# Optimization experiments

Measured on AMD Instinct MI355X. Metric: run time of the kernel, lower is better.

The kernel has to match this reference:

```python
import jax, jax.numpy as jnp
from jax import lax
import numpy as np

D_MODEL = 2048
BATCH = 4
SEQ = 4096
DEPTH = 1

MLSTM_HEADS = 4
MLSTM_DK = 256
MLSTM_DV = 256
MLSTM_CONV = 4
MLSTM_CHUNK = 64
RWKV_HEADS = 16
RWKV_HEAD = 64
RWKV_WIDTH = RWKV_HEADS * RWKV_HEAD
W_LORA = 96
A_LORA = 96
G_LORA = 256
PEER_HEADS = 8
N_KEYS = 128
N_EXPERTS = N_KEYS * N_KEYS
PEER_TOPK = 16
D_KEY = 256
EXPERT_BLOCK = 128
RMS_EPS = 1e-6
GN_EPS = 64e-5
L2_EPS = 1e-12

MLSTM_QK = MLSTM_HEADS * MLSTM_DK
MLSTM_V = MLSTM_HEADS * MLSTM_DV
MLSTM_COLS = 2 * MLSTM_QK + 2 * MLSTM_V + 2 * MLSTM_HEADS
RWKV_COLS = 3 * RWKV_WIDTH + W_LORA + A_LORA + G_LORA
GATE_COLS = 2 * D_MODEL
D_IN = MLSTM_COLS + RWKV_COLS + GATE_COLS


def rms_norm(x, gain):
    xf = x.astype(jnp.float32)
    y = xf * lax.rsqrt(jnp.mean(xf * xf, axis=-1, keepdims=True) + RMS_EPS)
    return (y * gain.astype(jnp.float32)).astype(x.dtype)


def split_columns(p, sizes):
    offsets = np.cumsum(np.array(sizes))[:-1].tolist()
    return jnp.split(p, offsets, axis=-1)


def token_shift(p):
    return jnp.pad(p, ((0, 0), (1, 0), (0, 0)))[:, :-1]


def causal_depthwise_conv(p, w):
    K, C = w.shape
    return lax.conv_general_dilated(
        p, w[:, None, :].astype(p.dtype), window_strides=(1,), padding=[(K - 1, 0)],
        dimension_numbers=('NWC', 'WIO', 'NWC'), feature_group_count=C)


def mlstm_chunkwise(q, k, v, ig, lf):
    B, H, T, DK = q.shape
    DV = v.shape[-1]
    L = MLSTM_CHUNK
    NC = T // L
    q = q * DK ** -0.5
    causal = jnp.tril(jnp.ones((L, L), dtype=bool))

    def chunks(t):
        return jnp.moveaxis(t.reshape(B, H, NC, L, *t.shape[3:]), 2, 0)

    def step(carry, xs):
        C, n, m = carry
        qc, kc, vc, igc, lfc = xs
        b = jnp.cumsum(lfc, axis=-1)
        dmat = b[..., :, None] - b[..., None, :] + igc[..., None, :]
        dmat = jnp.where(causal, dmat, -jnp.inf)
        inter = b + m[..., None]
        m_t = jnp.maximum(inter, jnp.max(dmat, axis=-1))
        s = jnp.einsum('bhtd,bhsd->bhts', qc, kc) * jnp.exp(dmat - m_t[..., None])
        w_inter = jnp.exp(inter - m_t)
        num = (jnp.einsum('bhts,bhsv->bhtv', s, vc)
               + w_inter[..., None] * jnp.einsum('bhtd,bhdv->bhtv', qc, C))
        den = jnp.sum(s, axis=-1) + w_inter * jnp.einsum('bhtd,bhd->bht', qc, n)
        h = num / jnp.maximum(jnp.abs(den), jnp.exp(-m_t))[..., None]
        g_end = b[..., -1:] - b + igc
        m_new = jnp.maximum(b[..., -1] + m, jnp.max(g_end, axis=-1))
        decay = jnp.exp(b[..., -1] + m - m_new)
        ws = jnp.exp(g_end - m_new[..., None])
        C_new = decay[..., None, None] * C + jnp.einsum('bhsd,bhsv->bhdv', kc * ws[..., None], vc)
        n_new = decay[..., None] * n + jnp.einsum('bhsd,bhs->bhd', kc, ws)
        return (C_new, n_new, m_new), h

    init = (jnp.zeros((B, H, DK, DV), jnp.float32),
            jnp.zeros((B, H, DK), jnp.float32),
            jnp.zeros((B, H), jnp.float32))
    _, h = lax.scan(step, init, tuple(chunks(t) for t in (q, k, v, ig, lf)))
    return jnp.moveaxis(h, 0, 2).reshape(B, H, T, DV)


def mlstm_branch(p, conv_w, b_i, b_f):
    B, T, _ = p.shape
    qk, v, o, i_pre, f_pre = split_columns(p, (2 * MLSTM_QK, MLSTM_V, MLSTM_V, MLSTM_HEADS, MLSTM_HEADS))
    qk = jax.nn.silu(causal_depthwise_conv(qk, conv_w))
    q, k = jnp.split(qk, 2, axis=-1)

    def heads(t):
        return t.reshape(B, T, MLSTM_HEADS, -1).transpose(0, 2, 1, 3).astype(jnp.float32)

    ig = (i_pre + b_i).astype(jnp.float32).transpose(0, 2, 1)
    lf = jax.nn.log_sigmoid((f_pre + b_f).astype(jnp.float32)).transpose(0, 2, 1)
    h = mlstm_chunkwise(heads(q), heads(k), heads(v), ig, lf)
    h = h.transpose(0, 2, 1, 3).reshape(B, T, MLSTM_V).astype(p.dtype)
    return jax.nn.sigmoid(o) * h


def wkv7_scan(r, decay, k, v, aa, bb):
    B, T, H, N = r.shape
    xs = tuple(jnp.moveaxis(t, 1, 0) for t in (r, decay, k, v, aa, bb))

    def step(S, inp):
        r_t, w_t, k_t, v_t, a_t, b_t = inp
        sa = jnp.einsum('bhvk,bhk->bhv', S, a_t)
        S = (S * w_t[:, :, None, :] + sa[..., None] * b_t[:, :, None, :]
             + v_t[..., None] * k_t[:, :, None, :])
        return S, jnp.einsum('bhvk,bhk->bhv', S, r_t)

    _, y = lax.scan(step, jnp.zeros((B, H, N, N), jnp.float32), xs)
    return jnp.moveaxis(y, 0, 1)


def rwkv7_branch(p, mu, w0, w2, a0, a2, g2, k_k, k_a, r_k, ln_w, ln_b):
    B, T, _ = p.shape
    p = p + (token_shift(p) - p) * mu
    r, k, v, wl, al, gl = split_columns(p, (RWKV_WIDTH, RWKV_WIDTH, RWKV_WIDTH, W_LORA, A_LORA, G_LORA))
    w = -jax.nn.softplus(-(w0 + jnp.tanh(wl) @ w2).astype(jnp.float32)) - 0.5
    decay = jnp.exp(-jnp.exp(w))
    a = jax.nn.sigmoid((a0 + al @ a2).astype(jnp.float32))
    g = jax.nn.sigmoid(gl) @ g2

    def heads(t):
        return t.astype(jnp.float32).reshape(B, T, RWKV_HEADS, RWKV_HEAD)

    kk = heads(k * k_k)
    kk = kk / jnp.maximum(jnp.sqrt(jnp.sum(kk * kk, axis=-1, keepdims=True)), L2_EPS)
    k = k.astype(jnp.float32) * (1.0 + (a - 1.0) * k_a)
    rh, kh, vh = heads(r), heads(k), heads(v)
    y = wkv7_scan(rh, heads(decay), kh, vh, -kk, kk * heads(a))
    mean = jnp.mean(y, axis=-1, keepdims=True)
    var = jnp.mean(jnp.square(y - mean), axis=-1, keepdims=True)
    y = ((y - mean) * lax.rsqrt(var + GN_EPS)).reshape(B, T, RWKV_WIDTH)
    y = y * ln_w.astype(jnp.float32) + ln_b.astype(jnp.float32)
    bonus = jnp.sum(rh * kh * r_k.astype(jnp.float32), axis=-1, keepdims=True) * vh
    y = y + bonus.reshape(B, T, RWKV_WIDTH)
    return y.astype(p.dtype) * g


def peer_ffn(xn, w_query, sub_keys, expert_u, expert_v):
    B, T, D = xn.shape
    NT = B * T
    xt = xn.reshape(NT, D)
    q = (xt @ w_query).reshape(NT, PEER_HEADS, 2, D_KEY // 2).astype(jnp.float32)
    s = jnp.einsum('nhpd,pkd->nhpk', q, sub_keys.astype(jnp.float32))
    v1, i1 = lax.top_k(s[:, :, 0], PEER_TOPK)
    v2, i2 = lax.top_k(s[:, :, 1], PEER_TOPK)
    cand = (v1[..., :, None] + v2[..., None, :]).reshape(NT, PEER_HEADS, PEER_TOPK * PEER_TOPK)
    best, ci = lax.top_k(cand, PEER_TOPK)
    e1 = jnp.take_along_axis(i1, ci // PEER_TOPK, axis=-1)
    e2 = jnp.take_along_axis(i2, ci % PEER_TOPK, axis=-1)
    idx = e1 * N_KEYS + e2
    gate = jax.nn.softmax(best, axis=-1)
    NB = NT // EXPERT_BLOCK
    HK = PEER_HEADS * PEER_TOPK
    xb = xt.reshape(NB, EXPERT_BLOCK, D)
    ib = idx.reshape(NB, EXPERT_BLOCK, HK)
    gb = gate.reshape(NB, EXPERT_BLOCK, HK)

    def block(args):
        xc, ic, gc = args
        act = jax.nn.gelu(jnp.einsum('cd,ced->ce', xc, expert_u[ic]), approximate=False)
        return jnp.einsum('ce,ced->cd', (gc * act).astype(xc.dtype), expert_v[ic])

    return lax.map(block, (xb, ib, gb)).reshape(B, T, D)


def setup_inputs(seed: int = 0) -> dict:
    key = jax.random.key(seed)
    ks = jax.random.split(key, 32)
    L = DEPTH

    def nrm(k, shape, scale):
        return jax.random.normal(k, shape, jnp.float32) * scale

    return {
        "x": nrm(ks[0], (BATCH, SEQ, D_MODEL), 1.0),
        "norm_mix_gain": 1.0 + nrm(ks[1], (L, D_MODEL), 0.05),
        "w_in": nrm(ks[2], (L, D_MODEL, D_IN), D_MODEL ** -0.5),
        "mlstm_conv": nrm(ks[3], (L, MLSTM_CONV, 2 * MLSTM_QK), MLSTM_CONV ** -0.5),
        "mlstm_b_i": nrm(ks[4], (L, MLSTM_HEADS), 0.1),
        "mlstm_b_f": jnp.linspace(3.0, 6.0, MLSTM_HEADS, dtype=jnp.float32)[None] + nrm(ks[5], (L, MLSTM_HEADS), 0.1),
        "rwkv_mu": jax.random.uniform(ks[6], (L, RWKV_COLS), jnp.float32),
        "rwkv_w0": nrm(ks[7], (L, RWKV_WIDTH), 0.5),
        "rwkv_w2": nrm(ks[8], (L, W_LORA, RWKV_WIDTH), W_LORA ** -0.5),
        "rwkv_a0": nrm(ks[9], (L, RWKV_WIDTH), 0.1),
        "rwkv_a2": nrm(ks[10], (L, A_LORA, RWKV_WIDTH), A_LORA ** -0.5),
        "rwkv_g2": nrm(ks[11], (L, G_LORA, RWKV_WIDTH), G_LORA ** -0.5),
        "rwkv_k_k": 0.85 + nrm(ks[12], (L, RWKV_WIDTH), 0.1),
        "rwkv_k_a": 1.0 + nrm(ks[13], (L, RWKV_WIDTH), 0.1),
        "rwkv_r_k": nrm(ks[14], (L, RWKV_HEADS, RWKV_HEAD), 0.1),
        "rwkv_ln_w": 1.0 + nrm(ks[15], (L, RWKV_WIDTH), 0.05),
        "rwkv_ln_b": nrm(ks[16], (L, RWKV_WIDTH), 0.01),
        "proj_mlstm": nrm(ks[17], (L, MLSTM_V, D_MODEL), MLSTM_V ** -0.5),
        "proj_rwkv": nrm(ks[18], (L, RWKV_WIDTH, D_MODEL), RWKV_WIDTH ** -0.5),
        "w_out": nrm(ks[19], (L, D_MODEL, D_MODEL), D_MODEL ** -0.5),
        "norm_ffn_gain": 1.0 + nrm(ks[20], (L, D_MODEL), 0.05),
        "peer_w_query": nrm(ks[21], (L, D_MODEL, PEER_HEADS * D_KEY), D_MODEL ** -0.5),
        "peer_sub_keys": nrm(ks[22], (L, 2, N_KEYS, D_KEY // 2), (D_KEY // 2) ** -0.5),
        "peer_u": nrm(ks[23], (L, N_EXPERTS, D_MODEL), D_MODEL ** -0.5),
        "peer_v": nrm(ks[24], (L, N_EXPERTS, D_MODEL), 0.5 * PEER_HEADS ** -0.5),
        "norm_final_gain": 1.0 + nrm(ks[25], (D_MODEL,), 0.05),
    }


def reference(x, norm_mix_gain, w_in, mlstm_conv, mlstm_b_i, mlstm_b_f, rwkv_mu, rwkv_w0, rwkv_w2,
              rwkv_a0, rwkv_a2, rwkv_g2, rwkv_k_k, rwkv_k_a, rwkv_r_k, rwkv_ln_w, rwkv_ln_b,
              proj_mlstm, proj_rwkv, w_out, norm_ffn_gain, peer_w_query, peer_sub_keys,
              peer_u, peer_v, norm_final_gain):
    h = x
    for l in range(DEPTH):
        xn = rms_norm(h, norm_mix_gain[l])
        p = xn @ w_in[l]
        p_m, p_r, p_g = split_columns(p, (MLSTM_COLS, RWKV_COLS, GATE_COLS))
        y_m = mlstm_branch(p_m, mlstm_conv[l], mlstm_b_i[l], mlstm_b_f[l])
        y_r = rwkv7_branch(p_r, rwkv_mu[l], rwkv_w0[l], rwkv_w2[l], rwkv_a0[l], rwkv_a2[l],
                           rwkv_g2[l], rwkv_k_k[l], rwkv_k_a[l], rwkv_r_k[l], rwkv_ln_w[l], rwkv_ln_b[l])
        g_m, g_r = jnp.split(jax.nn.sigmoid(p_g), 2, axis=-1)
        mixed = g_m * (y_m @ proj_mlstm[l]) + g_r * (y_r @ proj_rwkv[l])
        h = h + mixed @ w_out[l]
        h = h + peer_ffn(rms_norm(h, norm_ffn_gain[l]), peer_w_query[l], peer_sub_keys[l],
                         peer_u[l], peer_v[l])
    return rms_norm(h, norm_final_gain)
```

## Files before the change

kernel.hip:

```cpp
#include <hip/hip_runtime.h>
#include <hip/hip_cooperative_groups.h>
#include <cstdio>
namespace cg = cooperative_groups;

#define LAS __attribute__((address_space(3)))
typedef unsigned short bf16_t;
typedef short bf16x8 __attribute__((ext_vector_type(8)));
typedef float f32x4 __attribute__((ext_vector_type(4)));
typedef unsigned u32x4 __attribute__((ext_vector_type(4)));
typedef unsigned u32x2 __attribute__((ext_vector_type(2)));

constexpr int NT = 16384, SEQ = 4096, DM = 2048;
constexpr int LDPM = 4096, LDPR = 3584, LDPG = 4096, N1 = 11776;
constexpr size_t MiB = 1024ull * 1024ull;
constexpr size_t OFF_PM = 0, OFF_PR = 128 * MiB, OFF_PG = 240 * MiB, OFF_XN = 368 * MiB, OFF_WINT = 432 * MiB, OFF_WTS = 478 * MiB;
constexpr size_t OFF_PMT = OFF_WTS, OFF_PRT = OFF_WTS + 4 * MiB, OFF_WOT = OFF_WTS + 8 * MiB, OFF_WQT = OFF_WTS + 16 * MiB, OFF_WAT = OFF_WTS + 24 * MiB,
                 OFF_G2T = OFF_WTS + 25 * MiB, OFF_SUBK = OFF_WTS + 25 * MiB + 512 * 1024, WS_NEED = OFF_WTS + 26 * MiB;
constexpr size_t OFF_QC = OFF_XN, OFF_KC = OFF_XN + 32 * MiB, OFF_YR = OFF_WINT, OFF_Q = OFF_XN, OFF_XN2 = OFF_PR, OFF_PU = OFF_PM, OFF_PV = OFF_PM + 2048, OFF_SUBBAR = OFF_SUBK + 192 * 1024,
                 OFF_SCU = OFF_SUBK + 64 * 1024, OFF_SCV = OFF_SCU + 64 * 1024;
constexpr size_t DO_WLOG = 0, DO_AG = 32 * MiB, DO_GG = 64 * MiB, DO_ALORA = 96 * MiB, DO_GB = 112 * MiB, DO_GA = DO_GB + 256 * 1024, DO_GW = DO_GA + 256 * 1024;
constexpr int LDS_BYTES = 150528;

struct KP {
    const float *x, *g_mix, *w_in, *conv_w, *b_i, *b_f, *mu, *w0, *w2, *a0, *a2, *g2, *k_k, *k_a, *r_k, *ln_w, *ln_b, *proj_m, *proj_r, *w_out, *g_ffn,
        *w_query, *sub_keys, *peer_u, *peer_v, *g_final;
    float* out; unsigned char* ws;
};

typedef __bf16 bf16x2_t __attribute__((ext_vector_type(2)));
typedef float f32x2_t __attribute__((ext_vector_type(2)));
__device__ __forceinline__ unsigned cvt_pk_bf16(float lo, float hi) { f32x2_t v = {lo, hi}; bf16x2_t b = __builtin_convertvector(v, bf16x2_t); return __builtin_bit_cast(unsigned, b); }
__device__ __forceinline__ bf16_t f2bf(float f) { return (bf16_t)(cvt_pk_bf16(f, 0.f) & 0xffffu); }
__device__ __forceinline__ float bf2f(bf16_t h) { return __uint_as_float((unsigned)h << 16); }
__device__ __forceinline__ float bflo(unsigned u) { return __uint_as_float(u << 16); }
__device__ __forceinline__ float bfhi(unsigned u) { return __uint_as_float(u & 0xffff0000u); }
__device__ __forceinline__ float sigm(float x) { return __builtin_amdgcn_rcpf(1.f + __expf(-x)); }
template <int CTRL> __device__ __forceinline__ float dppf(float v) { return __builtin_bit_cast(float, __builtin_amdgcn_update_dpp(0, __builtin_bit_cast(int, v), CTRL, 0xF, 0xF, true)); }
template <int CTRL> __device__ __forceinline__ unsigned dppu(unsigned v) { return (unsigned)__builtin_amdgcn_update_dpp(0, (int)v, CTRL, 0xF, 0xF, true); }
__device__ __forceinline__ float red4(float v) { v += dppf<0xB1>(v); v += dppf<0x4E>(v); return v; }
__device__ __forceinline__ float red8(float v) { v = red4(v); v += dppf<0x141>(v); return v; }
__device__ __forceinline__ float red16(float v) { v = red8(v); v += dppf<0x140>(v); return v; }
__device__ __forceinline__ float rlane(float v, int l) { return __builtin_bit_cast(float, __builtin_amdgcn_readlane(__builtin_bit_cast(int, v), l)); }
__device__ __forceinline__ float wave_sum(float v) { v = red16(v); return rlane(v, 0) + rlane(v, 16) + rlane(v, 32) + rlane(v, 48); }
__device__ __forceinline__ unsigned wave_max_u32(unsigned v) {
    v = max(v, dppu<0xB1>(v)); v = max(v, dppu<0x4E>(v)); v = max(v, dppu<0x141>(v)); v = max(v, dppu<0x140>(v));
    unsigned a = (unsigned)__builtin_amdgcn_readlane((int)v, 0), b = (unsigned)__builtin_amdgcn_readlane((int)v, 16), c = (unsigned)__builtin_amdgcn_readlane((int)v, 32), d = (unsigned)__builtin_amdgcn_readlane((int)v, 48);
    return max(max(a, b), max(c, d));
}
__device__ __forceinline__ unsigned ordf(float f) { unsigned u = __float_as_uint(f); return (u & 0x80000000u) ? ~u : (u | 0x80000000u); }
__device__ __forceinline__ float unordf(unsigned k) { return __uint_as_float((k & 0x80000000u) ? (k ^ 0x80000000u) : ~k); }

__device__ __forceinline__ int tid_l() { int t = threadIdx.x; asm volatile("" : "+v"(t)); return t; }
template <class T> __device__ __forceinline__ T* lp(T* q) { asm volatile("" : "+s"(q)); return q; }
namespace pg8 {
constexpr int BM = 256, BK = 64, HALF = 128, HTB = HALF * BK * 2, STAGE_BYTES = 8 * HTB, NXCD = 8, WGM = 8;
__device__ __forceinline__ int lds_byte(int r, int c) { const int st = (r >> 4) * 2 + (c >> 5), rr = r & 15, cc = c & 31, ob = rr * 64 + cc * 2; return st * 1024 + (ob ^ (((ob >> 9) & 1) << 5)); }
__device__ __forceinline__ void stage_rc(int b, int& R, int& C) { const int st = b / 1024, sb = b % 1024, swz = sb ^ (((sb >> 9) & 1) << 5); R = (st >> 1) * 16 + swz / 64; C = (st & 1) * 32 + (swz % 64) / 2; }
__device__ __forceinline__ int perm32(int rho) { const int n = rho >> 4, i = rho & 15; return 8 * (i >> 2) + 4 * n + (i & 3); }
struct Unit { int pm, pn; };
struct Gemm { const bf16_t* A; const bf16_t* Bt; int M, N, K, lda, ldb; };
struct StaticOrder {
    int nM, nN, nwg, G, c;
    __device__ void init(int M, int N, int G_, int c_) { nM = M / BM; nN = N / BM; nwg = nM * nN; G = G_; c = c_; }
    __device__ bool next(int i, Unit& u) const {
        const long L = (long)i * G + c; if (L >= nwg) return false;
        int wgid = (int)L; { const int q = nwg / NXCD, r = nwg % NXCD, xcd = wgid % NXCD, off = wgid / NXCD; wgid = (xcd < r ? xcd * (q + 1) : r * (q + 1) + (xcd - r) * q) + off; }
        const int nig = WGM * nN, gid = wgid / nig, fm = gid * WGM, gsz = (nM - fm) < WGM ? (nM - fm) : WGM;
        u.pm = fm + ((wgid % nig) % gsz); u.pn = (wgid % nig) / gsz; return true;
    }
};

__device__ __forceinline__ void store8(bf16_t* p, f32x4 v0, f32x4 v1) {
    u32x4 w; w.x = cvt_pk_bf16(v0[0], v0[1]); w.y = cvt_pk_bf16(v0[2], v0[3]); w.z = cvt_pk_bf16(v1[0], v1[1]); w.w = cvt_pk_bf16(v1[2], v1[3]); *(u32x4*)p = w;
}
__device__ __forceinline__ void load8(const bf16_t* p, f32x4& v0, f32x4& v1) {
    const u32x4 w = *(const u32x4*)p; v0 = (f32x4){bflo(w.x), bfhi(w.x), bflo(w.y), bfhi(w.y)}; v1 = (f32x4){bflo(w.z), bfhi(w.z), bflo(w.w), bfhi(w.w)};
}

template <int mode> struct Epi {
    static constexpr bool PERM = true;
    unsigned char* ws; unsigned char* dob; const float* x; const float* w0; const float* a0;
    __device__ __forceinline__ void operator()(const f32x4 (&acc)[2][2][4][2], const Unit& u, int wr, int wc, int fr, int fq) const {
        const int row0 = u.pm * BM + wr * 64 + fr, cb = u.pn * BM + wc * 32 + 8 * fq;
#pragma unroll
        for (int ai = 0; ai < 2; ++ai)
#pragma unroll
            for (int m = 0; m < 4; ++m) {
                const size_t row = (size_t)(row0 + ai * HALF + m * 16);
#pragma unroll
                for (int bj = 0; bj < 2; ++bj) {
                    const int col = cb + bj * HALF;
                    f32x4 v0 = acc[ai][bj][m][0], v1 = acc[ai][bj][m][1];
                    if (mode == 0) {
                        if (col < 4096) store8((bf16_t*)(ws + OFF_PM) + row * LDPM + col, v0, v1);
                        else if (col < 7680) store8((bf16_t*)(ws + OFF_PR) + row * LDPR + (col - 4096), v0, v1);
                        else {
#pragma unroll
                            for (int j = 0; j < 4; ++j) { v0[j] = sigm(v0[j]); v1[j] = sigm(v1[j]); }
                            store8((bf16_t*)(ws + OFF_PG) + row * LDPG + (col - 7680), v0, v1);
                        }
                    } else if (mode == 1) {
                        if (col < 1024) {
                            const f32x4 b0 = *(const f32x4*)(w0 + col), b1 = *(const f32x4*)(w0 + col + 4);
#pragma unroll
// ... 105 lines not shown
            for (int b = 0; b < 2; ++b)
#pragma unroll
                for (int m = 0; m < 4; ++m)
#pragma unroll
                    for (int n = 0; n < 2; ++n) acc[a][b][m][n] = (f32x4){0.f, 0.f, 0.f, 0.f};
        cur = nxt; cA = nA; cB = nB; ++ui;
    }
    PG8_WAIT_V(0);
    if (wr == 0) PG8_BAR;
    PG8_BAR;
#undef PG8_SA
#undef PG8_SB
#undef PG8_STAGE
#undef PG8_LDA
#undef PG8_LDB
#undef PG8_MMA
#undef PG8_WAIT_V
#undef PG8_WAIT_L
#undef PG8_BAR
#undef PG8_SCHED
}
}

__device__ __forceinline__ void rmsnorm_rows(const float* src, const float* gain, bf16_t* dst, int gw, int nw, int lane) {
    for (int row = gw; row < NT; row += nw) {
        const f32x4* s = (const f32x4*)(src + (size_t)row * DM);
        f32x4 v[8]; float ss = 0.f;
#pragma unroll
        for (int i = 0; i < 8; ++i) { v[i] = s[i * 64 + lane]; ss += v[i][0] * v[i][0] + v[i][1] * v[i][1] + v[i][2] * v[i][2] + v[i][3] * v[i][3]; }
        ss = wave_sum(ss);
        const float r = rsqrtf(ss * (1.f / DM) + 1e-6f);
        u32x2* d = (u32x2*)(dst + (size_t)row * DM);
#pragma unroll
        for (int i = 0; i < 8; ++i) { const f32x4 gg = ((const f32x4*)gain)[i * 64 + lane]; u32x2 o; o.x = cvt_pk_bf16(v[i][0] * r * gg[0], v[i][1] * r * gg[1]); o.y = cvt_pk_bf16(v[i][2] * r * gg[2], v[i][3] * r * gg[3]); d[i * 64 + lane] = o; }
    }
}

__device__ __forceinline__ void tr_tile(const float* src, int ld, int c0, int nvalid, int k0, bf16_t* dst, int ldd, int r0, int kd0, LAS float* tile) {
    const int tid = tid_l();
#pragma unroll
    for (int i = 0; i < 2; ++i) {
        const int k = (tid >> 4) + 32 * i, c4 = (tid & 15) * 4;
        f32x4 v = (f32x4){0.f, 0.f, 0.f, 0.f};
        if (c4 < nvalid) v = *(const f32x4*)(src + (size_t)(k0 + k) * ld + c0 + c4);
        tile[k * 65 + c4] = v[0]; tile[k * 65 + c4 + 1] = v[1]; tile[k * 65 + c4 + 2] = v[2]; tile[k * 65 + c4 + 3] = v[3];
    }
    __syncthreads();
    {
        const int c = tid >> 3, k8 = (tid & 7) * 8;
        float f[8];
#pragma unroll
        for (int j = 0; j < 8; ++j) f[j] = tile[(k8 + j) * 65 + c];
        u32x4 w; w.x = cvt_pk_bf16(f[0], f[1]); w.y = cvt_pk_bf16(f[2], f[3]); w.z = cvt_pk_bf16(f[4], f[5]); w.w = cvt_pk_bf16(f[6], f[7]);
        *(u32x4*)(dst + (size_t)(r0 + c) * ldd + kd0 + k8) = w;
    }
    __syncthreads();
}

__device__ void phase_prep(const KP& p, LAS unsigned char* lds) {
    const int tid = tid_l(), lane = tid & 63, G = gridDim.x, bid = blockIdx.x;
    unsigned char* ws = p.ws;
    rmsnorm_rows(p.x, p.g_mix, (bf16_t*)(ws + OFF_XN), bid * 8 + (tid >> 6), G * 8, lane);
    LAS float* tile = (LAS float*)lds;
    for (int j = bid; j < 8960; j += G) {
        if (j < 5888) {
            const int rt = j >> 5, kt = j & 31; int c0, nv = 64;
            if (rt < 64) c0 = 64 * rt; else if (rt < 119) c0 = 4104 + 64 * (rt - 64); else if (rt == 119) { c0 = 4096; nv = 8; } else c0 = 7624 + 64 * (rt - 120);
            tr_tile(p.w_in, 11720, c0, nv, kt * 64, (bf16_t*)(ws + OFF_WINT), 2048, rt * 64, kt * 64, tile);
        } else if (j < 6400) { const int q = j - 5888, rt = q >> 4, kt = q & 15; tr_tile(p.proj_m, 2048, rt * 64, 64, kt * 64, (bf16_t*)(ws + OFF_PMT), 1024, rt * 64, kt * 64, tile); }
        else if (j < 6912) { const int q = j - 6400, rt = q >> 4, kt = q & 15; tr_tile(p.proj_r, 2048, rt * 64, 64, kt * 64, (bf16_t*)(ws + OFF_PRT), 1024, rt * 64, kt * 64, tile); }
        else if (j < 7936) { const int q = j - 6912, rt = q >> 5, kt = q & 31; tr_tile(p.w_out, 2048, rt * 64, 64, kt * 64, (bf16_t*)(ws + OFF_WOT), 2048, rt * 64, kt * 64, tile); }
        else { const int q = j - 7936, rt = q >> 5, kt = q & 31; tr_tile(p.w_query, 2048, rt * 64, 64, kt * 64, (bf16_t*)(ws + OFF_WQT), 2048, rt * 64, kt * 64, tile); }
    }
    const int gt = bid * 512 + tid, gn = G * 512;
    bf16_t* WAT = (bf16_t*)(ws + OFF_WAT);
    for (int i = gt; i < 2048 * 256; i += gn) { const int r = i >> 8, k = i & 255; float v = 0.f;
        if (r < 1024) { if (k < 96) v = p.w2[k * 1024 + r]; } else { if (k >= 96 && k < 192) v = p.a2[(k - 96) * 1024 + (r - 1024)]; }
        WAT[i] = f2bf(v); }
    bf16_t* G2T = (bf16_t*)(ws + OFF_G2T);
    for (int i = gt; i < 1024 * 256; i += gn) { const int r = i >> 8, k = i & 255; G2T[i] = f2bf(p.g2[k * 1024 + r]); }
    bf16_t* SK = (bf16_t*)(ws + OFF_SUBK);
    for (int i = gt; i < 2 * 128 * 128; i += gn) SK[i] = f2bf(p.sub_keys[i]);
    if (gt == 0) *(unsigned*)(ws + OFF_SUBBAR) = 0u;
}

__device__ __forceinline__ float bfel(const u32x4& w, int e) { const unsigned u = w[e >> 1]; return (e & 1) ? bfhi(u) : bflo(u); }
__device__ void phase_lora_prep(const KP& p) {
    const bf16_t* PR = (const bf16_t*)(p.ws + OFF_PR);
    bf16_t* AL = (bf16_t*)((unsigned char*)p.out + DO_ALORA);
    const int gt = blockIdx.x * 512 + threadIdx.x, gn = gridDim.x * 512;
    for (int i = gt; i < NT * 64; i += gn) {
        const int tok = i >> 6, g = i & 63;
        u32x4 o = (u32x4){0u, 0u, 0u, 0u};
        if (g < 24 || g >= 32) {
            const int sc = (g < 24) ? (3072 + 8 * g) : (3264 + 8 * (g - 32));
            const u32x4 cu = *(const u32x4*)(PR + (size_t)tok * LDPR + sc);
            u32x4 pv = (u32x4){0u, 0u, 0u, 0u};
            if ((tok & (SEQ - 1)) != 0) pv = *(const u32x4*)(PR + (size_t)(tok - 1) * LDPR + sc);
            const f32x4 m0 = *(const f32x4*)(p.mu + sc), m1 = *(const f32x4*)(p.mu + sc + 4);
            float f[8];
#pragma unroll
            for (int q = 0; q < 4; ++q) {
                const float c0 = bflo(cu[q]), c1 = bfhi(cu[q]), p0 = bflo(pv[q]), p1 = bfhi(pv[q]);
                const float mm0 = (q < 2) ? m0[2 * q] : m1[2 * q - 4], mm1 = (q < 2) ? m0[2 * q + 1] : m1[2 * q - 3];
                f[2 * q] = c0 + (p0 - c0) * mm0; f[2 * q + 1] = c1 + (p1 - c1) * mm1;
            }
            if (g < 12) {
#pragma unroll
                for (int q = 0; q < 8; ++q) f[q] = tanhf(f[q]);
            } else if (g >= 32) {
#pragma unroll
                for (int q = 0; q < 8; ++q) f[q] = sigm(f[q]);
            }
            o.x = cvt_pk_bf16(f[0], f[1]); o.y = cvt_pk_bf16(f[2], f[3]); o.z = cvt_pk_bf16(f[4], f[5]); o.w = cvt_pk_bf16(f[6], f[7]);
        }
        *(u32x4*)(AL + (size_t)tok * 512 + 8 * g) = o;
    }
    {
        const bf16_t* PM = (const bf16_t*)(p.ws + OFF_PM);
        bf16_t* QC = (bf16_t*)(p.ws + OFF_QC); bf16_t* KC = (bf16_t*)(p.ws + OFF_KC);
        for (int i = gt; i < (NT / 8) * 256; i += gn) {
            const int tb = i >> 8, col = (i & 255) * 8; const int tok0 = tb * 8, t0 = tok0 & (SEQ - 1);
            f32x4 cw[4][2];
#pragma unroll
            for (int j = 0; j < 4; ++j) { cw[j][0] = *(const f32x4*)(p.conv_w + j * 2048 + col); cw[j][1] = *(const f32x4*)(p.conv_w + j * 2048 + col + 4); }
            u32x4 raw[11];
#pragma unroll
            for (int q = 0; q < 11; ++q) { const bool neg = (t0 - 3 + q) < 0; u32x4 v = *(const u32x4*)(PM + (size_t)(tok0 + (neg ? 0 : q - 3)) * LDPM + col); if (neg) v = (u32x4){0u, 0u, 0u, 0u}; raw[q] = v; }
            const float scl = (col < 1024) ? 0.0625f : 1.f;
            bf16_t* dst = (col < 1024) ? (QC + (size_t)tok0 * 1024 + col) : (KC + (size_t)tok0 * 1024 + (col - 1024));
#pragma unroll
            for (int r = 0; r < 8; ++r) {
                float o[8];
#pragma unroll
                for (int e = 0; e < 8; ++e) {
                    const float c0 = (e < 4) ? cw[0][0][e] : cw[0][1][e - 4], c1 = (e < 4) ? cw[1][0][e] : cw[1][1][e - 4], c2 = (e < 4) ? cw[2][0][e] : cw[2][1][e - 4], c3 = (e < 4) ? cw[3][0][e] : cw[3][1][e - 4];
                    float sv = c0 * bfel(raw[r], e) + c1 * bfel(raw[r + 1], e) + c2 * bfel(raw[r + 2], e) + c3 * bfel(raw[r + 3], e);
                    o[e] = sv * sigm(sv) * scl;
                }
                u32x4 pk; pk.x = cvt_pk_bf16(o[0], o[1]); pk.y = cvt_pk_bf16(o[2], o[3]); pk.z = cvt_pk_bf16(o[4], o[5]); pk.w = cvt_pk_bf16(o[6], o[7]);
                *(u32x4*)(dst + (size_t)r * 1024) = pk;
            }
        }
    }
    {
        const int lane = threadIdx.x & 63, gw = blockIdx.x * 8 + (threadIdx.x >> 6), nw = gridDim.x * 8;
        float* GB = (float*)((unsigned char*)p.out + DO_GB); float* GA = (float*)((unsigned char*)p.out + DO_GA); float* GW = (float*)((unsigned char*)p.out + DO_GW);
        for (int task = gw; task < 1024; task += nw) {
            const int bh = task >> 6, c = task & 63, bb = bh >> 2, h = bh & 3; const size_t tok = (size_t)bb * SEQ + c * 64 + lane;
            const float iv = bf2f(PR[tok * LDPR + 3520 + h]) + p.b_i[h], fv = bf2f(PR[tok * LDPR + 3524 + h]) + p.b_f[h];
            float lf = fminf(fv, 0.f) - __logf(1.f + __expf(-fabsf(fv)));
#pragma unroll
            for (int d = 1; d < 64; d <<= 1) { const float y = __shfl_up(lf, d); if (lane >= d) lf += y; }
            const float bl = rlane(lf, 63);
            const int o = bh * SEQ + c * 64 + lane;
            GB[o] = lf; GA[o] = iv - lf; GW[o] = __expf(bl - lf + iv);
        }
    }
}

constexpr size_t OFF_YRAW = OFF_WINT, OFF_BON = OFF_WINT + 32 * MiB;
struct RwOps { f32x4 a0, a1, q0, q1, w0, w1, b0, b1, k0, k1; float v, br, kr; };
__device__ __forceinline__ f32x2_t lo2(f32x4 v) { return __builtin_shufflevector(v, v, 0, 1); }
__device__ __forceinline__ f32x2_t hi2(f32x4 v) { return __builtin_shufflevector(v, v, 2, 3); }
__device__ __forceinline__ f32x2_t fma2(f32x2_t a, f32x2_t b, f32x2_t c) { return __builtin_elementwise_fma(a, b, c); }
__device__ void rwkv_scan(const KP& p, int blk, LAS unsigned char* lds) {
// ... 378 lines not shown
                        for (int m = 0; m < 8; ++m) kx[m] = (kx[m] == M) ? 0u : kx[m];
                    }
                    top[pp] = tp;
                }
                unsigned cnd[4];
#pragma unroll
                for (int m = 0; m < 4; ++m) {
                    const float v1 = unordf((unsigned)__shfl((int)top[0], rb + ci[m]) & ~0x7Fu), v2 = unordf((unsigned)__shfl((int)top[1], rb + cj[m]) & ~0x7Fu);
                    cnd[m] = cv[m] ? ((ordf(v1 + v2) & ~0x3Fu) | (unsigned)(m * 16 + fr)) : 0u;
                }
                unsigned best = 0u;
                for (int it = 0; it < 16; ++it) {
                    unsigned M = max(max(cnd[0], cnd[1]), max(cnd[2], cnd[3]));
                    M = max(M, dppu<0xB1>(M)); M = max(M, dppu<0x4E>(M)); M = max(M, dppu<0x141>(M)); M = max(M, dppu<0x140>(M));
                    if (fr == it) best = M;
#pragma unroll
                    for (int m = 0; m < 4; ++m) cnd[m] = (cnd[m] == M) ? 0u : cnd[m];
                }
                const int ij = IJ[best & 0x3Fu];
                const float bv = unordf(best & ~0x3Fu);
                const int e1 = __shfl((int)top[0], rb + (ij >> 4)) & 0x7F, e2 = __shfl((int)top[1], rb + (ij & 15)) & 0x7F;
                const float mx = __shfl(bv, rb);
                const float ev = __expf(bv - mx);
                const float sum = red16(ev);
                TI[tokl * 128 + h * 16 + fr] = e1 * 128 + e2; TG[tokl * 128 + h * 16 + fr] = ev / sum;
            }
            __syncthreads();
        }
        for (int q = 0; q < 4; ++q) {
            const int tokl = 4 * w + q; const size_t tok = (size_t)tk0 + tokl;
            float xv[32], acc[32];
#pragma unroll
            for (int i = 0; i < 2; ++i)
#pragma unroll
                for (int hh = 0; hh < 2; ++hh) { const u32x4 x4 = *(const u32x4*)(XN2 + tok * DM + i * 1024 + lane * 16 + hh * 8);
#pragma unroll
                    for (int e = 0; e < 4; ++e) { xv[i * 16 + hh * 8 + 2 * e] = bflo(x4[e]); xv[i * 16 + hh * 8 + 2 * e + 1] = bfhi(x4[e]); } }
#pragma unroll
            for (int i = 0; i < 32; ++i) acc[i] = 0.f;
#pragma unroll 4
            for (int e = 0; e < 128; ++e) {
                const int idx = __builtin_amdgcn_readfirstlane(TI[tokl * 128 + e]);
                const float gate = __builtin_bit_cast(float, __builtin_amdgcn_readfirstlane(__builtin_bit_cast(int, TG[tokl * 128 + e])));
                const unsigned char* up = PU + (size_t)idx * 8192 + lane * 16; const unsigned char* vp = PV + (size_t)idx * 8192 + lane * 16;
                u32x4 u4[2], v4[2];
                u4[0] = *(const u32x4*)up; u4[1] = *(const u32x4*)(up + 1024); v4[0] = *(const u32x4*)vp; v4[1] = *(const u32x4*)(vp + 1024);
                const float su = SCU[idx], sv = SCV[idx];
                float d0 = 0.f, d1 = 0.f, d2 = 0.f, d3 = 0.f;
#pragma unroll
                for (int i = 0; i < 2; ++i)
#pragma unroll
                    for (int k = 0; k < 4; ++k) { const f32x2_t lo = __builtin_amdgcn_cvt_pk_f32_fp8((int)u4[i][k], false), hi = __builtin_amdgcn_cvt_pk_f32_fp8((int)u4[i][k], true);
                        d0 += xv[i * 16 + 4 * k] * lo.x; d1 += xv[i * 16 + 4 * k + 1] * lo.y; d2 += xv[i * 16 + 4 * k + 2] * hi.x; d3 += xv[i * 16 + 4 * k + 3] * hi.y; }
                const float act = wave_sum((d0 + d1) + (d2 + d3)) * su;
                const float coef = gate * 0.5f * act * (1.f + erff(act * 0.70710678118f)) * sv;
#pragma unroll
                for (int i = 0; i < 2; ++i)
#pragma unroll
                    for (int k = 0; k < 4; ++k) { const f32x2_t lo = __builtin_amdgcn_cvt_pk_f32_fp8((int)v4[i][k], false), hi = __builtin_amdgcn_cvt_pk_f32_fp8((int)v4[i][k], true);
                        acc[i * 16 + 4 * k] += coef * lo.x; acc[i * 16 + 4 * k + 1] += coef * lo.y; acc[i * 16 + 4 * k + 2] += coef * hi.x; acc[i * 16 + 4 * k + 3] += coef * hi.y; }
            }
            float ss = 0.f;
            float* orow = out + tok * DM + lane * 16;
#pragma unroll
            for (int i = 0; i < 2; ++i)
#pragma unroll
                for (int k = 0; k < 4; ++k) { const f32x4 h0 = *(const f32x4*)(orow + i * 1024 + 4 * k);
#pragma unroll
                    for (int j = 0; j < 4; ++j) { acc[i * 16 + 4 * k + j] += h0[j]; ss += acc[i * 16 + 4 * k + j] * acc[i * 16 + 4 * k + j]; } }
            ss = wave_sum(ss);
            const float r = rsqrtf(ss * (1.f / DM) + 1e-6f);
#pragma unroll
            for (int i = 0; i < 2; ++i)
#pragma unroll
                for (int k = 0; k < 4; ++k) { const f32x4 g0 = *(const f32x4*)(p.g_final + i * 1024 + lane * 16 + 4 * k); f32x4 o0;
#pragma unroll
                    for (int j = 0; j < 4; ++j) o0[j] = acc[i * 16 + 4 * k + j] * r * g0[j];
                    *(f32x4*)(orow + i * 1024 + 4 * k) = o0; }
        }
        __syncthreads();
    }
}

__global__ void __launch_bounds__(512) fwd_megakernel(KP p) {
    extern __shared__ __attribute__((aligned(16))) unsigned char smem[];
    LAS unsigned char* lds = (LAS unsigned char*)smem;
    cg::grid_group grid = cg::this_grid();
#define GRID_SYNC() do { asm volatile("s_waitcnt vmcnt(0) lgkmcnt(0)" ::: "memory"); __syncthreads(); grid.sync(); asm volatile("" ::: "memory"); } while (0)
    const int G = gridDim.x, bid = blockIdx.x;
    unsigned char* ws = p.ws; unsigned char* dob = (unsigned char*)p.out;

#define RUN_GEMM(MODE, ...) do { unsigned char* ws = lp(p.ws); unsigned char* dob = lp((unsigned char*)p.out); const pg8::Gemm g_ = pg8::Gemm{__VA_ARGS__}; pg8::StaticOrder S_; S_.init(g_.M, g_.N, G, bid); \
        const pg8::Epi<MODE> E_{ws, dob, p.x, p.w0, p.a0}; pg8::gemm_phase(lds, g_, S_, E_); } while (0)
    phase_prep(p, lds);
    GRID_SYNC();
    RUN_GEMM(0, (const bf16_t*)(ws + OFF_XN), (const bf16_t*)(ws + OFF_WINT), NT, N1, 2048, 2048, 2048);
    GRID_SYNC();
    phase_lora_prep(p);
    GRID_SYNC();
    RUN_GEMM(1, (const bf16_t*)(dob + DO_ALORA), (const bf16_t*)(ws + OFF_WAT), NT, 2048, 256, 512, 256);
    RUN_GEMM(2, (const bf16_t*)(dob + DO_ALORA) + 256, (const bf16_t*)(ws + OFF_G2T), NT, 1024, 256, 512, 256);
    GRID_SYNC();
    if (bid < 128) rwkv_scan(p, bid, lds);
    else {
        mlstm_run(p, bid - 128, lds);
        convert_tables(p, (bid - 128) * 8 + (tid_l() >> 6), 1024);
        __builtin_amdgcn_fence(__ATOMIC_RELEASE, "agent"); __syncthreads();
        if (threadIdx.x == 0) { unsigned* cnt = (unsigned*)(p.ws + OFF_SUBBAR); __hip_atomic_fetch_add(cnt, 1u, __ATOMIC_RELAXED, __HIP_MEMORY_SCOPE_AGENT);
            while (__hip_atomic_load(cnt, __ATOMIC_RELAXED, __HIP_MEMORY_SCOPE_AGENT) < 128u) __builtin_amdgcn_s_sleep(2); }
        __syncthreads(); __builtin_amdgcn_fence(__ATOMIC_ACQUIRE, "agent");
        { unsigned char* ws = lp(p.ws); unsigned char* dob = lp((unsigned char*)p.out); const pg8::Gemm g_ = pg8::Gemm{(const bf16_t*)(ws + OFF_PM) + 3072, (const bf16_t*)(ws + OFF_PMT), NT, 2048, 1024, LDPM, 1024};
          pg8::StaticOrder S_; S_.init(g_.M, g_.N, 128, bid - 128); const pg8::Epi<3> E_{ws, dob, p.x, p.w0, p.a0}; pg8::gemm_phase(lds, g_, S_, E_); }
    }
    GRID_SYNC();
    phase_rwkv_post(p);
    GRID_SYNC();
    RUN_GEMM(4, (const bf16_t*)(ws + OFF_YR), (const bf16_t*)(ws + OFF_PRT), NT, 2048, 1024, 1024, 1024);
    GRID_SYNC();
    RUN_GEMM(5, (const bf16_t*)(ws + OFF_PG), (const bf16_t*)(ws + OFF_WOT), NT, 2048, 2048, LDPG, 2048);
    GRID_SYNC();
    phase_norm2(p);
    GRID_SYNC();
    RUN_GEMM(6, (const bf16_t*)(ws + OFF_XN2), (const bf16_t*)(ws + OFF_WQT), NT, 2048, 2048, 2048, 2048);
    GRID_SYNC();
    phase_peer(p, lds);
}

extern "C" void kernel_launch(void* const* d_in, const int* in_sizes, int n_in, void* d_out, int out_size, void* d_ws, size_t ws_size, hipStream_t stream) {
    static int grid_blocks = 0;
    if (grid_blocks == 0) {
        if (n_in != 26 || out_size != NT * DM || ws_size < WS_NEED) { fprintf(stderr, "kernel_launch: unexpected shapes: n_in %d out %d ws %zu (need %zu)\n", n_in, out_size, ws_size, (size_t)WS_NEED); grid_blocks = -1; return; }
        int dev = 0, cus = 0, per_cu = 0;
        hipGetDevice(&dev);
        hipDeviceGetAttribute(&cus, hipDeviceAttributeMultiprocessorCount, dev);
        if (hipFuncSetAttribute((const void*)fwd_megakernel, hipFuncAttributeMaxDynamicSharedMemorySize, LDS_BYTES) != hipSuccess) { fprintf(stderr, "kernel_launch: hipFuncSetAttribute failed\n"); grid_blocks = -1; return; }
        hipOccupancyMaxActiveBlocksPerMultiprocessor(&per_cu, (const void*)fwd_megakernel, 512, LDS_BYTES);
        if (per_cu < 1) { fprintf(stderr, "kernel_launch: occupancy query says %d blocks per CU\n", per_cu); per_cu = 1; }
        (void)hipGetLastError();
        grid_blocks = cus * 1;
    }
    if (grid_blocks < 0) return;
    KP p{};
    const float** pp = (const float**)&p;
    for (int i = 0; i < 26; ++i) pp[i] = (const float*)d_in[i];
    p.out = (float*)d_out; p.ws = (unsigned char*)d_ws;
    void* args[] = {&p};
    hipError_t e = hipLaunchCooperativeKernel((void*)fwd_megakernel, dim3(grid_blocks), dim3(512), args, LDS_BYTES, stream);
    if (e != hipSuccess) fprintf(stderr, "cooperative launch failed: %s (grid %d)\n", hipGetErrorString(e), grid_blocks);
}
```

Before: 3.662 ms.

## Replace cooperative grid syncs with hierarchical per-XCD atomic barrier

Adds a two-level software grid barrier. Blocks first arrive on a per-XCD counter, then one leader per XCD arrives on a top-level counter, and generation words release the waiters. Block counts per XCD are discovered once after the first grid sync and cached in LDS. This is meant to cut cross-die atomic traffic and latency compared with cg::grid.sync at the eight phase boundaries. The cost is extra complexity and spin loops that break out on a timeout, which could silently desynchronise phases if the timeout is ever hit.

```diff
diff --git a/kernel.hip b/kernel.hip
--- a/kernel.hip
+++ b/kernel.hip
@@ -16,10 +16,11 @@
 constexpr size_t OFF_PM = 0, OFF_PR = 128 * MiB, OFF_PG = 240 * MiB, OFF_XN = 368 * MiB, OFF_WINT = 432 * MiB, OFF_WTS = 478 * MiB;
 constexpr size_t OFF_PMT = OFF_WTS, OFF_PRT = OFF_WTS + 4 * MiB, OFF_WOT = OFF_WTS + 8 * MiB, OFF_WQT = OFF_WTS + 16 * MiB, OFF_WAT = OFF_WTS + 24 * MiB,
                  OFF_G2T = OFF_WTS + 25 * MiB, OFF_SUBK = OFF_WTS + 25 * MiB + 512 * 1024, WS_NEED = OFF_WTS + 26 * MiB;
-constexpr size_t OFF_QC = OFF_XN, OFF_KC = OFF_XN + 32 * MiB, OFF_YR = OFF_WINT, OFF_Q = OFF_XN, OFF_XN2 = OFF_PR, OFF_PU = OFF_PM, OFF_PV = OFF_PM + 2048, OFF_SUBBAR = OFF_SUBK + 192 * 1024,
+constexpr size_t OFF_QC = OFF_XN, OFF_KC = OFF_XN + 32 * MiB, OFF_YR = OFF_WINT, OFF_Q = OFF_XN, OFF_XN2 = OFF_PR, OFF_PU = OFF_PM, OFF_PV = OFF_PM + 2048, OFF_SUBBAR = OFF_SUBK + 192 * 1024, OFF_XBAR = OFF_SUBBAR + 256,
                  OFF_SCU = OFF_SUBK + 64 * 1024, OFF_SCV = OFF_SCU + 64 * 1024;
 constexpr size_t DO_WLOG = 0, DO_AG = 32 * MiB, DO_GG = 64 * MiB, DO_ALORA = 96 * MiB, DO_GB = 112 * MiB, DO_GA = DO_GB + 256 * 1024, DO_GW = DO_GA + 256 * 1024;
 constexpr int LDS_BYTES = 150528;
+#define XCD_BAR_WORDS 3456
 
 struct KP {
     const float *x, *g_mix, *w_in, *conv_w, *b_i, *b_f, *mu, *w0, *w2, *a0, *a2, *g2, *k_k, *k_a, *r_k, *ln_w, *ln_b, *proj_m, *proj_r, *w_out, *g_ffn,
@@ -291,6 +292,7 @@
     bf16_t* SK = (bf16_t*)(ws + OFF_SUBK);
     for (int i = gt; i < 2 * 128 * 128; i += gn) SK[i] = f2bf(p.sub_keys[i]);
     if (gt == 0) *(unsigned*)(ws + OFF_SUBBAR) = 0u;
+    for (int i = gt; i < XCD_BAR_WORDS; i += gn) ((unsigned*)(ws + OFF_XBAR))[i] = 0u;
 }
 
 __device__ __forceinline__ float bfel(const u32x4& w, int e) { const unsigned u = w[e >> 1]; return (e & 1) ? bfhi(u) : bflo(u); }
@@ -835,6 +837,66 @@
     }
 }
 
+#define XB_TMO      128
+#define XB_XCNT(j)  (256  + 64 * (j))
+#define XB_XSUB(j)  (1280 + 64 * (j))
+#define XB_XGEN(j)  (2304 + 64 * (j))
+#define XB_TOP      3328
+#define XB_TOPGEN   3392
+#define XB_SPIN_CAP (1u << 18)
+__device__ __forceinline__ unsigned xb_ld(unsigned* p)              { return __hip_atomic_load(p, __ATOMIC_RELAXED, __HIP_MEMORY_SCOPE_AGENT); }
+__device__ __forceinline__ unsigned xb_add(unsigned* p, unsigned v) { return __hip_atomic_fetch_add(p, v, __ATOMIC_RELAXED, __HIP_MEMORY_SCOPE_AGENT); }
+__device__ __forceinline__ unsigned xb_xcc_id() { return (unsigned)__builtin_amdgcn_s_getreg((3 << 11) | 20) & 0xFu; }
+#define XB_SPIN(cond, bar) do { unsigned _sp = 0; while (cond) { __builtin_amdgcn_s_sleep(1); \
+    if ((++_sp & 255u) == 0u) { if (xb_ld(&(bar)[XB_TMO])) break; if (_sp > XB_SPIN_CAP) { atomicAdd(&(bar)[XB_TMO], 1u); break; } } } } while (0)
+struct XcdBarrier { unsigned* bar; unsigned x; volatile LAS unsigned* st; };
+__device__ __forceinline__ XcdBarrier xcd_barrier_post(unsigned* bar, volatile LAS unsigned* st) {
+    XcdBarrier b; b.bar = bar; b.x = xb_xcc_id(); b.st = st;
+    if (threadIdx.x == 0) (void)xb_add(&bar[XB_XCNT(b.x)], 1u);
+    return b;
+}
+__device__ __forceinline__ void xcd_barrier_complete(unsigned* bar, unsigned x, unsigned& nloc, unsigned& nx) {
+    const unsigned G = gridDim.x * gridDim.y * gridDim.z;
+    unsigned sum, cnt, mine, sp = 0u;
+    for (;;) {
+        sum = 0u; cnt = 0u; mine = 0u;
+#pragma unroll
+        for (unsigned j = 0; j < 16; ++j) { const unsigned c = xb_ld(&bar[XB_XCNT(j)]); sum += c; cnt += (c > 0u) ? 1u : 0u; mine = (j == x) ? c : mine; }
+        if (sum == G) break;
+        __builtin_amdgcn_s_sleep(1);
+        if ((++sp & 255u) == 0u) { if (xb_ld(&bar[XB_TMO])) break; if (sp > XB_SPIN_CAP) { atomicAdd(&bar[XB_TMO], 1u); break; } }
+    }
+    nloc = mine > 0u ? mine : 1u; nx = cnt > 0u ? cnt : 1u;
+}
+__device__ __forceinline__ void xcd_barrier(const XcdBarrier& b) {
+    asm volatile("s_waitcnt vmcnt(0)" ::: "memory");
+    __syncthreads();
+    if (threadIdx.x == 0) {
+        unsigned* bar = b.bar;
+        __builtin_amdgcn_s_waitcnt(0);
+        unsigned nloc = b.st[0], nx = b.st[1];
+        if (nloc == 0u) { xcd_barrier_complete(bar, b.x, nloc, nx); b.st[0] = nloc; b.st[1] = nx; }
+        const unsigned old = xb_add(&bar[XB_XSUB(b.x)], 1u);
+        const unsigned gen = old / nloc;
+        if (old + 1u == (gen + 1u) * nloc) {
+            __builtin_amdgcn_fence(__ATOMIC_RELEASE, "agent");
+            asm volatile("s_waitcnt vmcnt(0)" ::: "memory");
+            const unsigned og = xb_add(&bar[XB_TOP], 1u);
+            const unsigned tg = og / nx;
+            if (og + 1u == (tg + 1u) * nx) xb_add(&bar[XB_TOPGEN], 1u);
+            else XB_SPIN(xb_ld(&bar[XB_TOPGEN]) == tg, bar);
+            __builtin_amdgcn_fence(__ATOMIC_ACQUIRE, "agent");
+            xb_add(&bar[XB_XGEN(b.x)], 1u);
+            asm volatile("s_waitcnt vmcnt(0)" ::: "memory");
+        } else {
+            XB_SPIN(xb_ld(&bar[XB_XGEN(b.x)]) == gen, bar);
+            __builtin_amdgcn_fence(__ATOMIC_ACQUIRE, "agent");
+            asm volatile("s_waitcnt vmcnt(0)" ::: "memory");
+        }
+    }
+    __syncthreads();
+}
+
 __global__ void __launch_bounds__(512) fwd_megakernel(KP p) {
     extern __shared__ __attribute__((aligned(16))) unsigned char smem[];
     LAS unsigned char* lds = (LAS unsigned char*)smem;
@@ -845,15 +907,19 @@
 
 #define RUN_GEMM(MODE, ...) do { unsigned char* ws = lp(p.ws); unsigned char* dob = lp((unsigned char*)p.out); const pg8::Gemm g_ = pg8::Gemm{__VA_ARGS__}; pg8::StaticOrder S_; S_.init(g_.M, g_.N, G, bid); \
         const pg8::Epi<MODE> E_{ws, dob, p.x, p.w0, p.a0}; pg8::gemm_phase(lds, g_, S_, E_); } while (0)
+    volatile LAS unsigned* xst = (volatile LAS unsigned*)(lds + 150512);
+    if (threadIdx.x < 4) xst[threadIdx.x] = 0u;
     phase_prep(p, lds);
     GRID_SYNC();
+    const XcdBarrier xbar = xcd_barrier_post((unsigned*)(p.ws + OFF_XBAR), xst);
+#define XSYNC() do { xcd_barrier(xbar); asm volatile("" ::: "memory"); } while (0)
     RUN_GEMM(0, (const bf16_t*)(ws + OFF_XN), (const bf16_t*)(ws + OFF_WINT), NT, N1, 2048, 2048, 2048);
-    GRID_SYNC();
+    XSYNC();
     phase_lora_prep(p);
-    GRID_SYNC();
+    XSYNC();
     RUN_GEMM(1, (const bf16_t*)(dob + DO_ALORA), (const bf16_t*)(ws + OFF_WAT), NT, 2048, 256, 512, 256);
     RUN_GEMM(2, (const bf16_t*)(dob + DO_ALORA) + 256, (const bf16_t*)(ws + OFF_G2T), NT, 1024, 256, 512, 256);
-    GRID_SYNC();
+    XSYNC();
     if (bid < 128) rwkv_scan(p, bid, lds);
     else {
         mlstm_run(p, bid - 128, lds);
@@ -865,17 +931,17 @@
         { unsigned char* ws = lp(p.ws); unsigned char* dob = lp((unsigned char*)p.out); const pg8::Gemm g_ = pg8::Gemm{(const bf16_t*)(ws + OFF_PM) + 3072, (const bf16_t*)(ws + OFF_PMT), NT, 2048, 1024, LDPM, 1024};
           pg8::StaticOrder S_; S_.init(g_.M, g_.N, 128, bid - 128); const pg8::Epi<3> E_{ws, dob, p.x, p.w0, p.a0}; pg8::gemm_phase(lds, g_, S_, E_); }
     }
-    GRID_SYNC();
+    XSYNC();
     phase_rwkv_post(p);
-    GRID_SYNC();
+    XSYNC();
     RUN_GEMM(4, (const bf16_t*)(ws + OFF_YR), (const bf16_t*)(ws + OFF_PRT), NT, 2048, 1024, 1024, 1024);
-    GRID_SYNC();
+    XSYNC();
     RUN_GEMM(5, (const bf16_t*)(ws + OFF_PG), (const bf16_t*)(ws + OFF_WOT), NT, 2048, 2048, LDPG, 2048);
-    GRID_SYNC();
+    XSYNC();
     phase_norm2(p);
-    GRID_SYNC();
+    XSYNC();
     RUN_GEMM(6, (const bf16_t*)(ws + OFF_XN2), (const bf16_t*)(ws + OFF_WQT), NT, 2048, 2048, 2048, 2048);
-    GRID_SYNC();
+    XSYNC();
     phase_peer(p, lds);
 }
 
```

New measurement: 3.497 ms. 1.05x faster.
